# Performance work log

Measured on AMD Instinct MI355X. Metric: run time of the kernel, lower is better.

The kernel has to match this reference:

```python
"""Hybrid parallel-head-group backbone for a diffusion / flow-matching generator.

Inputs : x (BATCH, SEQ, D_MODEL) noisy latent tokens on a GRID_W-wide grid,
         c (BATCH, D_MODEL) conditioning vector, ctx (BATCH, CTX_LEN, D_MODEL)
         context tokens (un-noised prefix), c_ctx (D_MODEL,) constant context
         conditioning vector, plus all per-layer weights stacked over DEPTH.
Output : (BATCH, SEQ, D_MODEL) latent stream after DEPTH layers.
Each layer: adaLN-modulated input -> ONE combined input projection whose columns
are split among four head groups (MLA attention, chunked spatial-gating MLP,
multi-scale pooling, 2-D Fourier mixing) -> concatenation -> ONE output
projection -> DeepNorm post-LN residual; then adaLN-modulated SwiGLU FFN with
DeepNorm post-LN residual. Context tokens use the same weights, c_ctx
modulation, and read only context tokens.
"""
import jax, jax.numpy as jnp
from jax import lax


D_MODEL = 1024
BATCH = 8
SEQ = 2048
DEPTH = 4

GRID_W = 64
CTX_LEN = 256
N_HEADS = 8
QK_NOPE = 64
QK_ROPE = 32
V_DIM = 64
Q_LORA = 256
KV_LORA = 128
ROPE_BASE = 10000.0
Q_BLOCK = 128
SGU_DIM = 256
SGU_HEADS = 4
CHUNK = 128
POOL_DIM = 256
POOL_WINDOWS = (2, 4, 8, 16)
N_POOL = len(POOL_WINDOWS)
POOL_GDIM = POOL_DIM // N_POOL
FOURIER_DIM = 256
FOURIER_HEADS = 4
ATTN_DIM = N_HEADS * V_DIM
MIX_DIM = ATTN_DIM + SGU_DIM + POOL_DIM + FOURIER_DIM
OFF_Q = 0
OFF_KV = OFF_Q + Q_LORA
OFF_KR = OFF_KV + KV_LORA
OFF_SGU = OFF_KR + QK_ROPE
OFF_POOL = OFF_SGU + 2 * SGU_DIM
OFF_FOURIER = OFF_POOL + POOL_DIM
IN_DIM = OFF_FOURIER + FOURIER_DIM
D_FF = ((8 * D_MODEL + 3 * 256 - 1) // (3 * 256)) * 256
LN_EPS = 1e-6
DEEPNORM_ALPHA = (2.0 * DEPTH) ** 0.25
DEEPNORM_BETA = (8.0 * DEPTH) ** -0.25


def layer_norm(x, g, b):
    xf = x.astype(jnp.float32)
    mu = jnp.mean(xf, axis=-1, keepdims=True)
    var = jnp.mean(jnp.square(xf - mu), axis=-1, keepdims=True)
    return ((xf - mu) * lax.rsqrt(var + LN_EPS)).astype(x.dtype) * g + b


def rms_norm(x, g):
    xf = x.astype(jnp.float32)
    return (xf * lax.rsqrt(jnp.mean(jnp.square(xf), axis=-1, keepdims=True) + LN_EPS)).astype(x.dtype) * g


def axial_rope_angles(length):
    rows = length // GRID_W
    row = jnp.repeat(jnp.arange(rows), GRID_W).astype(jnp.float32)
    col = jnp.tile(jnp.arange(GRID_W), rows).astype(jnp.float32)
    n_freq = QK_ROPE // 4
    inv_freq = ROPE_BASE ** (-jnp.arange(n_freq, dtype=jnp.float32) / n_freq)
    return row[:, None] * inv_freq, col[:, None] * inv_freq


def rotate(x, ang):
    k = x.shape[-1] // 2
    x1, x2 = x[..., :k], x[..., k:]
    cos = jnp.cos(ang)[None, :, None, :].astype(x.dtype)
    sin = jnp.sin(ang)[None, :, None, :].astype(x.dtype)
    return jnp.concatenate([x1 * cos - x2 * sin, x1 * sin + x2 * cos], axis=-1)


def axial_rope(x, angles):
    ang_r, ang_c = angles
    half = x.shape[-1] // 2
    return jnp.concatenate([rotate(x[..., :half], ang_r), rotate(x[..., half:], ang_c)], axis=-1)


def mla_qkv(proj, q_norm, w_uq, kv_norm, w_uk, w_uv, angles):
    B, L, _ = proj.shape
    cq = rms_norm(proj[..., OFF_Q:OFF_KV], q_norm)
    ckv = rms_norm(proj[..., OFF_KV:OFF_KR], kv_norm)
    k_rope = proj[..., OFF_KR:OFF_SGU][:, :, None, :]
    q = (cq @ w_uq).reshape(B, L, N_HEADS, QK_NOPE + QK_ROPE)
    k_nope = (ckv @ w_uk).reshape(B, L, N_HEADS, QK_NOPE)
    v = (ckv @ w_uv).reshape(B, L, N_HEADS, V_DIM)
    q_nope, q_rope = q[..., :QK_NOPE], q[..., QK_NOPE:]
    if angles is not None:
        q_rope = axial_rope(q_rope, angles)
        k_rope = axial_rope(k_rope, angles)
    q = jnp.concatenate([q_nope, q_rope], axis=-1)
    k = jnp.concatenate([k_nope, jnp.broadcast_to(k_rope, (B, L, N_HEADS, QK_ROPE))], axis=-1)
    return q, k, v


def attend(q, k, v):
    s = jnp.einsum('bqhd,bkhd->bhqk', q, k).astype(jnp.float32) * (QK_NOPE + QK_ROPE) ** -0.5
    p = jax.nn.softmax(s, axis=-1).astype(v.dtype)
    return jnp.einsum('bhqk,bkhd->bqhd', p, v)


def blocked_attend(q, k, v):
    B, L, H, d = q.shape
    nb = L // Q_BLOCK
    qb = q.reshape(B, nb, Q_BLOCK, H, d).transpose(1, 0, 2, 3, 4)
    ob = lax.map(lambda qi: attend(qi, k, v), qb)
    return ob.transpose(1, 0, 2, 3, 4).reshape(B, L, H * V_DIM)


def spatial_gating(uv, g, b, w_s, b_s):
    B, L, _ = uv.shape
    u, v = uv[..., :SGU_DIM], uv[..., SGU_DIM:]
    v = layer_norm(v, g, b).reshape(B, L // CHUNK, CHUNK, SGU_HEADS, SGU_DIM // SGU_HEADS)
    mixed = jnp.einsum('gpq,bnqgc->bnpgc', w_s, v) + b_s.T[:, :, None]
    return u * mixed.reshape(B, L, SGU_DIM)


def multiscale_pool(p, w_pool, pool_scale):
    B, L, _ = p.shape
    cs = jnp.concatenate([jnp.zeros((B, 1, POOL_DIM), jnp.float32),
                          jnp.cumsum(p.astype(jnp.float32), axis=1)], axis=1)
    t = jnp.arange(L)
    outs = []
    for gi, w in enumerate(POOL_WINDOWS):
        lo = jnp.clip(t - w // 2, 0, L)
        hi = jnp.clip(t + w // 2, 0, L)
        seg = cs[:, :, gi * POOL_GDIM:(gi + 1) * POOL_GDIM]
        mean = (seg[:, hi] - seg[:, lo]) / (hi - lo).astype(jnp.float32)[None, :, None]
        tok = p[..., gi * POOL_GDIM:(gi + 1) * POOL_GDIM]
        outs.append((mean.astype(p.dtype) - tok) @ w_pool[gi])
    return jnp.concatenate(outs, axis=-1) * pool_scale


def fourier_mix(f, w_f):
    B, L, _ = f.shape
    fh = f.astype(jnp.float32).reshape(B, L, FOURIER_HEADS, FOURIER_DIM // FOURIER_HEADS)
    spec = jnp.fft.fft2(fh, axes=(1, 3), norm='ortho').real
    return spec.astype(f.dtype).reshape(B, L, FOURIER_DIM) @ w_f


def local_mixers(proj, sgu_g, sgu_b, w_s, b_s, w_pool, pool_scale, w_f):
    return jnp.concatenate([
        spatial_gating(proj[..., OFF_SGU:OFF_POOL], sgu_g, sgu_b, w_s, b_s),
        multiscale_pool(proj[..., OFF_POOL:OFF_FOURIER], w_pool, pool_scale),
        fourier_mix(proj[..., OFF_FOURIER:IN_DIM], w_f),
    ], axis=-1)


def residual_tail(x, mix, g1, sh2, sc2, g2, w_out, ln1g, ln1b, w1, w3, w2, ln2g, ln2b):
    x = layer_norm(DEEPNORM_ALPHA * x + g1 * (mix @ w_out), ln1g, ln1b)
    h = x * (1.0 + sc2) + sh2
    ffn = (jax.nn.silu(h @ w1) * (h @ w3)) @ w2
    return layer_norm(DEEPNORM_ALPHA * x + g2 * ffn, ln2g, ln2b)


def setup_inputs(seed: int = 0) -> dict:
    key = jax.random.key(seed)
    ks = jax.random.split(key, 32)
    f32 = jnp.float32

    def nrm(k, shape, scale):
        return jax.random.normal(k, shape, f32) * scale

    def gain(k, shape):
        return 1.0 + 0.02 * jax.random.normal(k, shape, f32)

    beta = DEEPNORM_BETA
    return {
        'x': nrm(ks[0], (BATCH, SEQ, D_MODEL), 1.0),
        'c': nrm(ks[1], (BATCH, D_MODEL), 1.0),
        'ctx': nrm(ks[2], (BATCH, CTX_LEN, D_MODEL), 1.0),
        'c_ctx': nrm(ks[3], (D_MODEL,), 1.0),
        'w_mod': nrm(ks[4], (DEPTH, D_MODEL, 6 * D_MODEL), 0.5 * D_MODEL ** -0.5),
        'b_mod': nrm(ks[5], (DEPTH, 6 * D_MODEL), 0.02),
        'w_in': nrm(ks[6], (DEPTH, D_MODEL, IN_DIM), D_MODEL ** -0.5),
        'q_norm': gain(ks[7], (DEPTH, Q_LORA)),
        'w_uq': nrm(ks[8], (DEPTH, Q_LORA, N_HEADS * (QK_NOPE + QK_ROPE)), Q_LORA ** -0.5),
        'kv_norm': gain(ks[9], (DEPTH, KV_LORA)),
        'w_uk': nrm(ks[10], (DEPTH, KV_LORA, N_HEADS * QK_NOPE), KV_LORA ** -0.5),
        'w_uv': nrm(ks[11], (DEPTH, KV_LORA, N_HEADS * V_DIM), KV_LORA ** -0.5),
        'sgu_ln_g': gain(ks[12], (DEPTH, SGU_DIM)),
        'sgu_ln_b': nrm(ks[13], (DEPTH, SGU_DIM), 0.02),
        'w_spatial': nrm(ks[14], (DEPTH, SGU_HEADS, CHUNK, CHUNK), CHUNK ** -0.5),
        'b_spatial': gain(ks[15], (DEPTH, SGU_HEADS, CHUNK)),
        'w_pool': nrm(ks[16], (DEPTH, N_POOL, POOL_GDIM, POOL_GDIM), POOL_GDIM ** -0.5),
        'pool_scale': gain(ks[17], (DEPTH, POOL_DIM)),
        'w_fourier': nrm(ks[18], (DEPTH, FOURIER_DIM, FOURIER_DIM), FOURIER_DIM ** -0.5),
        'w_out': nrm(ks[19], (DEPTH, MIX_DIM, D_MODEL), beta * MIX_DIM ** -0.5),
        'ln1_g': gain(ks[20], (DEPTH, D_MODEL)),
        'ln1_b': nrm(ks[21], (DEPTH, D_MODEL), 0.02),
        'w_ffn1': nrm(ks[22], (DEPTH, D_MODEL, D_FF), D_MODEL ** -0.5),
        'w_ffn3': nrm(ks[23], (DEPTH, D_MODEL, D_FF), D_MODEL ** -0.5),
        'w_ffn2': nrm(ks[24], (DEPTH, D_FF, D_MODEL), beta * D_FF ** -0.5),
        'ln2_g': gain(ks[25], (DEPTH, D_MODEL)),
        'ln2_b': nrm(ks[26], (DEPTH, D_MODEL), 0.02),
    }


def reference(x, c, ctx, c_ctx, w_mod, b_mod, w_in, q_norm, w_uq, kv_norm, w_uk, w_uv,
              sgu_ln_g, sgu_ln_b, w_spatial, b_spatial, w_pool, pool_scale, w_fourier,
              w_out, ln1_g, ln1_b, w_ffn1, w_ffn3, w_ffn2, ln2_g, ln2_b):
    B, L, _ = x.shape
    angles = axial_rope_angles(L)
    silu_c = jax.nn.silu(c)
    silu_cc = jax.nn.silu(c_ctx)
    x_ctx = ctx
    for l in range(DEPTH):
        last = l == DEPTH - 1
        mod = silu_c @ w_mod[l] + b_mod[l]
        sh1, sc1, g1, sh2, sc2, g2 = [m[:, None, :] for m in jnp.split(mod, 6, axis=-1)]
        mod_c = silu_cc @ w_mod[l] + b_mod[l]
        sh1c, sc1c, g1c, sh2c, sc2c, g2c = jnp.split(mod_c, 6, axis=-1)

        h = x * (1.0 + sc1) + sh1
        h_c = x_ctx * (1.0 + sc1c) + sh1c
        proj = h @ w_in[l]
        proj_c = h_c @ w_in[l]

        q, k, v = mla_qkv(proj, q_norm[l], w_uq[l], kv_norm[l], w_uk[l], w_uv[l], angles)
        q_c, k_c, v_c = mla_qkv(proj_c, q_norm[l], w_uq[l], kv_norm[l], w_uk[l], w_uv[l], None)

        attn = blocked_attend(q, jnp.concatenate([k_c, k], axis=1), jnp.concatenate([v_c, v], axis=1))
        mix = jnp.concatenate([attn, local_mixers(proj, sgu_ln_g[l], sgu_ln_b[l], w_spatial[l], b_spatial[l],
                                                  w_pool[l], pool_scale[l], w_fourier[l])], axis=-1)
        x_new = residual_tail(x, mix, g1, sh2, sc2, g2, w_out[l], ln1_g[l], ln1_b[l],
                              w_ffn1[l], w_ffn3[l], w_ffn2[l], ln2_g[l], ln2_b[l])

        if not last:
            attn_c = attend(q_c, k_c, v_c).reshape(B, x_ctx.shape[1], ATTN_DIM)
            mix_c = jnp.concatenate([attn_c, local_mixers(proj_c, sgu_ln_g[l], sgu_ln_b[l], w_spatial[l],
                                                          b_spatial[l], w_pool[l], pool_scale[l],
                                                          w_fourier[l])], axis=-1)
            x_ctx = residual_tail(x_ctx, mix_c, g1c, sh2c, sc2c, g2c, w_out[l], ln1_g[l], ln1_b[l],
                                  w_ffn1[l], w_ffn3[l], w_ffn2[l], ln2_g[l], ln2_b[l])
        x = x_new
    return x
```

## Files before the change

### kernel.hip

```cpp
#include <hip/hip_runtime.h>
#include <hip/hip_cooperative_groups.h>
#include <cstdio>
#include <cstdint>
namespace cg = cooperative_groups;
__device__ __forceinline__ int otid() { int t = threadIdx.x; asm volatile("" : "+v"(t)); return t; }
namespace pg8 {
#define PG8_LAS __attribute__((address_space(3)))
typedef unsigned short bf16_t;
typedef short bf16x8 __attribute__((ext_vector_type(8)));
typedef float f32x4 __attribute__((ext_vector_type(4)));
typedef unsigned u32x4 __attribute__((ext_vector_type(4)));
constexpr int BM = 256, BK = 64, HALF = 128, HTB = HALF * BK * 2  , STAGE_BYTES = 8 * HTB, NXCD = 8, WGM = 8;

__host__ __device__ __forceinline__ int lds_byte(int r, int c) { const int st = (r >> 4) * 2 + (c >> 5), rr = r & 15, cc = c & 31, ob = rr * 64 + cc * 2; return st * 1024 + (ob ^ (((ob >> 9) & 1) << 5)); }
__host__ __device__ __forceinline__ void stage_rc(int b, int& R, int& C) { const int st = b / 1024, sb = b % 1024, swz = sb ^ (((sb >> 9) & 1) << 5); R = (st >> 1) * 16 + swz / 64; C = (st & 1) * 32 + (swz % 64) / 2; }
__host__ __device__ __forceinline__ int perm32(int rho) { const int n = rho >> 4, i = rho & 15; return 8 * (i >> 2) + 4 * n + (i & 3); }

struct Unit { int pm, pn; };
struct Gemm { const bf16_t* A; const bf16_t* Bt; int M, N; };

struct StaticOrder {
    int nM, nN, nwg, G, c;
    __host__ __device__ void init(int M, int N, int G_, int c_) { nM = M / BM; nN = N / BM; nwg = nM * nN; G = G_; c = c_; }
    __host__ __device__ bool next(int i, Unit& u) const {
// ... 69 lines not shown
            const char* a1 = cA + (size_t)(t + 1) * kstep;
            const char* a2 = last ? nA : cA + (size_t)(t + 2) * kstep; const char* b2 = last ? nB : cB + (size_t)(t + 2) * kstep;
            const char* a3 = a2 + kstep; const char* b3 = b2 + kstep;
            if (last && has_next) S.a_ready(nxt);
            if constexpr (SP2) {
            PG8_LDB(B0, 0, 0); PG8_LDB(B1, 0, 1); PG8_SCHED; PG8_LDA(At, 0, 0); PG8_STAGE(PG8_SA(1, 1), a1 + hstepA, voffA);
            PG8_WAIT_V(8); PG8_WAIT_L(0); PG8_BAR; PG8_MMA(0, 0, At, B0); PG8_MMA(0, 1, At, B1); PG8_BAR; PG8_SCHED;
            PG8_LDA(At, 0, 1); PG8_STAGE(PG8_SB(0, 0), b2, voffB); PG8_STAGE(PG8_SB(0, 1), b2 + hstepB, voffB); PG8_STAGE(PG8_SA(0, 0), a2, voffA);
            PG8_WAIT_V(8); PG8_WAIT_L(0); PG8_BAR; PG8_MMA(1, 0, At, B0); PG8_MMA(1, 1, At, B1); PG8_BAR; PG8_SCHED;
            PG8_LDB(B0, 1, 0); PG8_LDB(B1, 1, 1); PG8_SCHED; PG8_LDA(At, 1, 0); PG8_STAGE(PG8_SA(0, 1), a2 + hstepA, voffA);
            PG8_WAIT_V(8); PG8_WAIT_L(0); PG8_BAR; PG8_MMA(0, 0, At, B0); PG8_MMA(0, 1, At, B1); PG8_BAR; PG8_SCHED;
            PG8_LDA(At, 1, 1); PG8_STAGE(PG8_SB(1, 0), b3, voffB); PG8_STAGE(PG8_SB(1, 1), b3 + hstepB, voffB); PG8_STAGE(PG8_SA(1, 0), a3, voffA);
            PG8_WAIT_V(8); PG8_WAIT_L(0); PG8_BAR; PG8_MMA(1, 0, At, B0); PG8_MMA(1, 1, At, B1); PG8_BAR; PG8_SCHED;
            } else {
            PG8_LDB(B0, 0, 0); PG8_SCHED; PG8_LDA(At, 0, 0); PG8_STAGE(PG8_SA(1, 1), a1 + hstepA, voffA);
            PG8_WAIT_L(8); PG8_BAR; PG8_WAIT_L(0); PG8_MMA(0, 0, At, B0); PG8_BAR; PG8_SCHED;
            PG8_LDB(B1, 0, 1); PG8_STAGE(PG8_SB(0, 0), b2, voffB);
            PG8_BAR; PG8_WAIT_L(0); PG8_MMA(0, 1, At, B1); PG8_BAR;
            PG8_LDA(At, 0, 1); PG8_STAGE(PG8_SA(0, 0), a2, voffA);
            PG8_BAR; PG8_WAIT_L(0); PG8_MMA(1, 0, At, B0); PG8_BAR; PG8_SCHED;
            PG8_STAGE(PG8_SB(0, 1), b2 + hstepB, voffB);
            PG8_WAIT_V(6); PG8_BAR; PG8_MMA(1, 1, At, B1); PG8_BAR;
            PG8_LDB(B0, 1, 0); PG8_SCHED; PG8_LDA(At, 1, 0); PG8_STAGE(PG8_SA(0, 1), a2 + hstepA, voffA);
            PG8_WAIT_L(8); PG8_BAR; PG8_WAIT_L(0); PG8_MMA(0, 0, At, B0); PG8_BAR; PG8_SCHED;
            PG8_LDB(B1, 1, 1); PG8_STAGE(PG8_SB(1, 0), b3, voffB);
            PG8_BAR; PG8_WAIT_L(0); PG8_MMA(0, 1, At, B1); PG8_BAR;
            PG8_LDA(At, 1, 1); PG8_STAGE(PG8_SA(1, 0), a3, voffA);
            PG8_BAR; PG8_WAIT_L(0); PG8_MMA(1, 0, At, B0); PG8_BAR; PG8_SCHED;
            PG8_STAGE(PG8_SB(1, 1), b3 + hstepB, voffB);
            PG8_WAIT_V(6); PG8_BAR; PG8_MMA(1, 1, At, B1); PG8_BAR;
            }
        }
        if constexpr (ALIGN_EPI) { if (wr == 0) PG8_BAR; }
        if constexpr (!Epi::AFTER_DRAIN) { int fr2 = fr, fq2 = fq; asm volatile("" : "+v"(fr2), "+v"(fq2));
            E(acc, cur, wr, wc, fr2, fq2); S.done(cur); }
        if (!has_next) break;
#pragma unroll
        for (int a = 0; a < 2; ++a)
#pragma unroll
            for (int b = 0; b < 2; ++b)
#pragma unroll
                for (int m = 0; m < 4; ++m)
#pragma unroll
                    for (int n = 0; n < 2; ++n) acc[a][b][m][n] = (f32x4){zf, zf, zf, zf};
        cur = nxt; cA = nA; cB = nB; ++ui;
        if constexpr (ALIGN_EPI) { if (wr == 1) PG8_BAR; }
    }
    PG8_WAIT_V(0);
    if constexpr (!ALIGN_EPI) { if (wr == 0) PG8_BAR; }
    PG8_BAR;
    if constexpr (Epi::AFTER_DRAIN) { E.fused(acc, cur, wr, wc, fr, fq, lds, wid, lane); S.done(cur); }
#undef PG8_SA
#undef PG8_SB
#undef PG8_STAGE
#undef PG8_LDA
#undef PG8_LDB
#undef PG8_MMA
#undef PG8_WAIT_V
#undef PG8_WAIT_L
#undef PG8_BAR
#undef PG8_SCHED
}
}

#define LAS __attribute__((address_space(3)))
typedef unsigned short bf16;
typedef float f32x2 __attribute__((ext_vector_type(2)));
// ... 28 lines not shown
constexpr int PO_KR = 384, PO_SU = 416, PO_SV = 672, PO_POOL = 928, PO_F = 1184, IN_DIM = 1440;
constexpr float LN_EPS = 1e-6f;
constexpr float ALPHA = 1.6817928305074290f;
constexpr float QSCALE = 0.10206207261596575f * 1.4426950408889634f;

constexpr size_t WS_XRES = 0;
constexpr size_t WS_HA   = WS_XRES + (size_t)MTOK * DM * 4;
constexpr size_t WS_PROJ = WS_HA + (size_t)MTOK * DM * 2;
constexpr size_t WS_QLAT = WS_PROJ + (size_t)MTOK * NPROJ * 2;
constexpr size_t WS_QCTX = WS_QLAT + (size_t)64 * SEQ * 96 * 2;
constexpr size_t WS_K    = WS_QCTX + (size_t)64 * CTXL * 96 * 2;
constexpr size_t WS_VT   = WS_K + (size_t)64 * NKEY * 96 * 2;
constexpr size_t WS_U    = WS_PROJ;
static_assert((size_t)MTOK * DFF * 2 <= WS_VT - WS_PROJ, "U overlay");
constexpr size_t WS_GTL  = WS_VT + (size_t)64 * 64 * NKEY * 2;
constexpr size_t WS_GTC  = WS_GTL + (size_t)2048 * 4096 * 2;
constexpr size_t WS_MIX  = WS_GTC + (size_t)2048 * 512 * 2;
constexpr size_t WS_WIN  = WS_MIX + (size_t)MTOK * MIXD * 2;
constexpr size_t WS_WQK  = WS_WIN + (size_t)1536 * 1024 * 2;
constexpr size_t WS_WV   = WS_WQK + (size_t)1280 * 384 * 2;
constexpr size_t WS_WF   = WS_WV + (size_t)512 * 384 * 2;
constexpr size_t WS_WOUT = WS_WF + (size_t)512 * 256 * 2;
constexpr size_t WS_W13  = WS_WOUT + (size_t)1024 * 1280 * 2;
constexpr size_t WS_W2   = WS_W13 + (size_t)5632 * 1024 * 2;
constexpr size_t WS_WPOOL= WS_W2 + (size_t)1024 * 2816 * 2;
constexpr size_t WS_WS   = WS_WPOOL + (size_t)4 * 64 * 64 * 2;
constexpr size_t WS_CSL  = WS_WS + (size_t)4 * 128 * 128 * 2;
constexpr size_t WS_CSC  = WS_CSL + (size_t)2048 * 4096 * 2;
constexpr size_t WS_MOD  = WS_CSC + (size_t)256 * 512 * 2;
constexpr size_t WS_ROPE = WS_MOD + (size_t)4 * 9 * 6144 * 4;
constexpr size_t WS_STQ  = WS_ROPE + (size_t)2048 * 32 * 4;
constexpr size_t WS_STKV = WS_STQ + (size_t)MTOK * 4 * 4;
constexpr size_t WS_ST   = WS_STKV + (size_t)MTOK * 4 * 4;
constexpr size_t WS_CTL  = WS_ST + (size_t)MTOK * 2 * 4;
constexpr size_t CTL_BYTES = 16384;
constexpr size_t WS_END  = WS_CTL + CTL_BYTES;
constexpr int MISC_OFF = 139264;

constexpr int LDS_BYTES = 147456;

struct Params { const float* in[27]; float* out; unsigned char* ws; int ph_lo, ph_hi; };
DI const float* inp(const Params& p, int i) { asm volatile("" : "+s"(i)); return p.in[i]; }
DI unsigned char* wsp(const Params& p) { unsigned char* w = p.ws; asm volatile("" : "+s"(w)); return w; }

#define XB_TMO      128
#define XB_XCNT(j)  (256  + 64 * (j))
#define XB_XSUB(j)  (1280 + 64 * (j))
#define XB_XGEN(j)  (2304 + 64 * (j))
#define XB_TOP      3328
#define XB_TOPGEN   3392
#define XCD_BAR_WORDS 3456
#define XB_SPIN_CAP (1u << 18)

__device__ __forceinline__ unsigned xb_ld(unsigned* p)              { return __hip_atomic_load(p, __ATOMIC_RELAXED, __HIP_MEMORY_SCOPE_AGENT); }
__device__ __forceinline__ unsigned xb_add(unsigned* p, unsigned v) { return __hip_atomic_fetch_add(p, v, __ATOMIC_RELAXED, __HIP_MEMORY_SCOPE_AGENT); }
__device__ __forceinline__ unsigned xb_xcc_id() { return (unsigned)__builtin_amdgcn_s_getreg((3 << 11) | 20) & 0xFu; }
#define XB_SPIN(cond, bar) do { unsigned _sp = 0; while (cond) { __builtin_amdgcn_s_sleep(1); \
    if ((++_sp & 255u) == 0u) { if (xb_ld(&(bar)[XB_TMO])) break; if (_sp > XB_SPIN_CAP) { atomicAdd(&(bar)[XB_TMO], 1u); break; } } } } while (0)

struct XcdBarrier {
    unsigned* bar; unsigned x;
    volatile LAS unsigned* st;
};

__device__ __forceinline__ XcdBarrier xcd_barrier_post(unsigned* bar, volatile LAS unsigned* st) {
    XcdBarrier b; b.bar = bar; b.x = xb_xcc_id(); b.st = st;
    if (threadIdx.x == 0) (void)xb_add(&bar[XB_XCNT(b.x)], 1u);
    return b;
// ... 241 lines not shown
    DI void done(const pg8::Unit&) const {}
};
constexpr int CW_GCTX = 3584;
struct SchedG {
    int c; unsigned* cnt;
    DI bool next(int i, pg8::Unit& u) const {
        int L;
        if (c < 224) { L = c + 224 * i; if (L >= 1456) return false; }
        else { if (i >= 4) return false; L = 1456 + (c - 224) + 32 * i; }
        if (L < 176) { u.pm = 64 + (L & 7); u.pn = L >> 3; }
        else StaticOrderT<NLAT, 2 * DFF>::map(L - 176, u);
        return true;
    }
    DI void a_ready(const pg8::Unit&) const {}
    DI void done(const pg8::Unit& u) const {
        if (u.pm >= 64) {
            asm volatile("s_waitcnt vmcnt(0)" ::: "memory");
            __syncthreads();
            if (otid() == 0) { __builtin_amdgcn_fence(__ATOMIC_RELEASE, "agent"); asm volatile("s_waitcnt vmcnt(0)" ::: "memory"); (void)xb_add(cnt, 1u); }
        }
    }
};
constexpr int CW_ECTX = 3648;
DI void publish_block(unsigned* cnt) {
    asm volatile("s_waitcnt vmcnt(0)" ::: "memory");
    __syncthreads();
    if (otid() == 0) { __builtin_amdgcn_fence(__ATOMIC_RELEASE, "agent"); asm volatile("s_waitcnt vmcnt(0)" ::: "memory"); (void)xb_add(cnt, 1u); }
}
template <int M, int N> struct StaticOrderSig {
    int G, c; unsigned* cnt;
    DI bool next(int i, pg8::Unit& u) const { const int L = i * G + c; if (L >= StaticOrderT<M, N>::nwg) return false; StaticOrderT<M, N>::map(L, u); return true; }
    DI void a_ready(const pg8::Unit&) const {}
    DI void done(const pg8::Unit&) const { publish_block(cnt); }
};
struct SchedHC {
    int c; unsigned* cnt; unsigned target;
    DI bool next(int i, pg8::Unit& u) const { if (i > 0 || c < 224 || c >= 256) return false; const int k = c - 224; u.pm = k & 7; u.pn = k >> 3; return true; }
    DI void a_ready(const pg8::Unit&) const {
        if (otid() == 0) { unsigned sp = 0; while (xb_ld(cnt) < target) { __builtin_amdgcn_s_sleep(1); if (++sp > (1u << 22)) break; }
            __builtin_amdgcn_fence(__ATOMIC_ACQUIRE, "agent"); asm volatile("s_waitcnt vmcnt(0)" ::: "memory"); }
        __syncthreads();
    }
    DI void done(const pg8::Unit&) const {}
};
template <int LDA, int LDB, int KDIM, class Sched, class Epi> DI void run_gemm_s(LAS unsigned char* lds, const bf16* A, const bf16* Bt, int M, int N, const Sched& S, const Epi& E) {
    pg8::Gemm g{A, Bt, M, N};
    pg8::gemm_phase<Epi, Sched, true, true, LDA, LDB, KDIM>(lds, g, S, E);
    __syncthreads();
}
template <int LDA, int LDB, int KDIM, int M, int N, class Epi> DI void run_gemm(LAS unsigned char* lds, const bf16* A, const bf16* Bt, int G, int c, const Epi& E) {
    pg8::Gemm g{A, Bt, M, N};
    StaticOrderT<M, N> S; S.G = G; S.c = c;
    pg8::gemm_phase<Epi, StaticOrderT<M, N>, true, true, LDA, LDB, KDIM>(lds, g, S, E);
    __syncthreads();
}

template <int NR> DI void row_pass_n(const float* const (&src)[NR], const float* lg, const float* lb, float* const (&dstx)[NR], bf16* const (&dsth)[NR],
                                     const float* const (&sc)[NR], const float* const (&sh)[NR], float* const (&stat)[NR], bool has_stat, bool has_x, bool has_h, int lane) {
    f32x4 v[NR][4]; float s[NR];
#pragma unroll
    for (int r = 0; r < NR; ++r) { const f32x4* xr = (const f32x4*)src[r] + lane; s[r] = 0.f;
#pragma unroll
        for (int j = 0; j < 4; ++j) { v[r][j] = xr[64 * j]; } }
    if (lg) {
#pragma unroll
        for (int r = 0; r < NR; ++r)
// ... 442 lines not shown
            b2.y = pk2(o1[4 * i4 + 2] * c0 + mg[(16 + 4 * i4 + 2) * 64] * c1, o1[4 * i4 + 3] * c0 + mg[(16 + 4 * i4 + 3) * 64] * c1);
            *(u32x2*)(orow + 8 * i4 + 4 * hh) = a; *(u32x2*)(orow + 32 + 8 * i4 + 4 * hh) = b2;
        }
    }
    __syncthreads();
}

DI void attn_any(const Params& p, int item, LAS unsigned char* lds) {
    unsigned char* ws = wsp(p);
    const bool isl = item < 1024;
    const int bh = isl ? (item >> 4) : ((item - 1024) >> 1), qb = isl ? (item & 15) : ((item - 1024) & 1), b = bh >> 3, h = bh & 7;
    const bf16* Qp = isl ? (const bf16*)(ws + WS_QLAT) + ((size_t)bh * SEQ + qb * 128) * 96 : (const bf16*)(ws + WS_QCTX) + ((size_t)bh * CTXL + qb * 128) * 96;
    const bf16* Kp = (const bf16*)(ws + WS_K) + (size_t)bh * NKEY * 96;
    const bf16* Vtp = (const bf16*)(ws + WS_VT) + (size_t)bh * 64 * NKEY;
    bf16* outp = (bf16*)(ws + WS_MIX) + (size_t)(isl ? (b * SEQ + qb * 128) : (NLAT + b * CTXL + qb * 128)) * MIXD + h * 64;
    attn_item(Qp, Kp, Vtp, isl ? NKEY : CTXL, outp, lds);
    if (!isl) publish_block((unsigned*)(ws + WS_CTL) + CW_ECTX);
}

#ifndef PROBE_REP_SUB
#define PROBE_REP_SUB -1
#endif
#ifndef PROBE_SYNCS
#define PROBE_SYNCS 0
#endif
constexpr int NSUB = 13 + (PROBE_REP_SUB >= 0 ? 1 : 0), NSTEP = 2 + NSUB * DEPTH;
__global__ void __launch_bounds__(512, 2) mk_fwd(Params p) {
    extern __shared__ __attribute__((aligned(16))) unsigned char lds_raw[];
    LAS unsigned char* lds = (LAS unsigned char*)lds_raw;
    cg::grid_group grid = cg::this_grid();
    volatile LAS unsigned* MISC = (volatile LAS unsigned*)(lds + MISC_OFF);
    if (threadIdx.x < 4) MISC[threadIdx.x] = 0u;
    __syncthreads();
    const XcdBarrier xbar = xcd_barrier_post((unsigned*)(p.ws + WS_CTL), MISC);
    if (p.ph_lo < 0) grid.sync();
    for (int st = __builtin_amdgcn_readfirstlane(p.ph_lo); st < __builtin_amdgcn_readfirstlane(p.ph_hi); st = __builtin_amdgcn_readfirstlane(st + 1)) {
        int G = gridDim.x, bid = blockIdx.x; asm volatile("" : "+s"(G), "+s"(bid));
        const int vcu = (G % 8 == 0) ? (bid % 8) * (G / 8) + bid / 8 : bid;
        const int ngw = G * 8, gthreads = G * 512;
        const int tid = otid(), lane = tid & 63, wave = tid >> 6, gw = bid * 8 + wave, gtid = bid * 512 + tid;
        const int l = (st - 1) / NSUB, subx = (st - 1) - l * NSUB, sub = (st == 0) ? 100 : (st == NSTEP - 1) ? 101 : ((PROBE_REP_SUB >= 0 && subx > PROBE_REP_SUB) ? subx - 1 : subx);
        const bool need_sync = !(sub == 3 || sub == 4 || sub == 5 || sub == 7 || sub == 8 || sub == 100);
        if (st > __builtin_amdgcn_readfirstlane(p.ph_lo) && need_sync) xcd_barrier(xbar);
        unsigned char* ws = wsp(p);
        float* XRES = (float*)(ws + WS_XRES); bf16* HA = (bf16*)(ws + WS_HA); bf16* PROJ = (bf16*)(ws + WS_PROJ);
        bf16* MIX = (bf16*)(ws + WS_MIX); bf16* U = (bf16*)(ws + WS_U);
        const float* MOD = (const float*)(ws + WS_MOD);
        float* STQ = (float*)(ws + WS_STQ); float* STKV = (float*)(ws + WS_STKV);
        const bool last = (l == DEPTH - 1);
        const int Mtail = last ? NLAT : MTOK;
        const float* modl = MOD + (size_t)l * 9 * 6144;
        if (PROBE_SYNCS > 0 && sub == 101) { for (int i = 0; i < PROBE_SYNCS; ++i) xcd_barrier(xbar); }
        switch (sub) {
        case 100: phase_prologue(p, lds, G, bid); break;
        case 101: {
            rows_phase(p, 2, NLAT, inp(p, 25) + (DEPTH - 1) * DM, inp(p, 26) + (DEPTH - 1) * DM, modl, 0, 0, gw, ngw, lane);
        } break;
        case 0: {
            const float* lg = (l == 0) ? nullptr : inp(p, 25) + (l - 1) * DM; const float* lb = (l == 0) ? nullptr : inp(p, 26) + (l - 1) * DM;
            rows_phase(p, l == 0 ? 0 : 1, MTOK, lg, lb, modl, 1024, 0, gw, ngw, lane);
            phase_convert(p, l, lds, gw, ngw, lane, gtid, gthreads);
        } break;
        case 1: {
            EpiProj E{PROJ, STQ, STKV};
            run_gemm<DM, DM, DM, MTOK, NPROJ>(lds, HA, (const bf16*)(ws + WS_WIN), G, bid, E);
        } break;
        case 2: {
            EpiQK E{(bf16*)(ws + WS_QLAT), (bf16*)(ws + WS_QCTX), (bf16*)(ws + WS_K), STQ, STKV, (const float*)(ws + WS_ROPE)};
            run_gemm<NPROJ, 384, 384, MTOK, 1280>(lds, PROJ, (const bf16*)(ws + WS_WQK), G, bid, E);
        } break;
        case 3: {
            EpiVt E{(bf16*)(ws + WS_VT), STKV};
            run_gemm<384, NPROJ, 384, 512, MTOK>(lds, (const bf16*)(ws + WS_WV), PROJ, G, (bid + G - 104) % G, E);
        } break;
        case 4: {
            EpiGt E{(bf16*)(ws + WS_GTL), (bf16*)(ws + WS_GTC)};
            run_gemm<256, NPROJ, 256, 512, MTOK>(lds, (const bf16*)(ws + WS_WF), PROJ + PO_F, G, (bid + G - 104) % G, E);
        } break;
        case 5: {
            int first, cnt;
            if (G == 256) { if (bid < 104) { first = bid * 5; cnt = 5; } else if (bid < 248) { first = 520 + (bid - 104) * 4; cnt = 4; } else { first = 1096 + (bid - 248) * 7; cnt = 7; } }
            else { first = bid; cnt = (1152 - bid + G - 1) / G; }
            for (int k = 0; k < cnt; ++k) { const int it = (G == 256) ? first + k : first + k * G;
                if (it < 576) sgu_item(p, l, it >> 2, it & 3, lds); else pool_item(p, l, (it - 576) >> 2, (it - 576) & 3, lds); }
            krope_items(p, gtid, gthreads);
        } break;
        case 6: {
            EpiDft E{MIX, 0, SEQ};
            run_gemm<4096, 4096, 4096, 2048, 2048>(lds, (const bf16*)(ws + WS_CSL), (const bf16*)(ws + WS_GTL), G, vcu, E);
        } break;
        case 7: {
            if (!last) { EpiDft E{MIX, NLAT, CTXL};
              StaticOrderSig<256, 2048> S{G, (vcu + G - 64) % G, (unsigned*)(ws + WS_CTL) + CW_ECTX};
              run_gemm_s<512, 512, 512>(lds, (const bf16*)(ws + WS_CSC), (const bf16*)(ws + WS_GTC), 256, 2048, S, E); }
        } break;
        case 8: {
            if (G == 256) {
                int first, cnt, citem = -1;
                if (vcu < 64) { first = 2 * vcu; cnt = 2; } else if (vcu < 72) { first = 128 + 5 * (vcu - 64); cnt = 5; }
                else if (vcu < 104) { first = 168 + 3 * (vcu - 72); cnt = 3; } else { first = 264 + 5 * (vcu - 104); cnt = 5; if (!last && vcu < 232) citem = 1024 + (vcu - 104); }
                if (citem >= 0) attn_any(p, citem, lds);
                for (int k = 0; k < cnt; ++k) attn_any(p, first + k, lds);
                if (!last) {
                    SchedHC S{vcu + 152, (unsigned*)(ws + WS_CTL) + CW_ECTX, 136u * (unsigned)(l + 1)};
                    EpiRes E2{(l == 0) ? inp(p, 2) : XRES + (size_t)NLAT * DM, XRES + (size_t)NLAT * DM, (const float*)(ws + WS_ST) + 2 * NLAT, (l == 0) ? nullptr : inp(p, 25) + (l - 1) * DM, (l == 0) ? nullptr : inp(p, 26) + (l - 1) * DM, modl, 2048, 64};
                    run_gemm_s<MIXD, MIXD, MIXD>(lds, MIX + (size_t)NLAT * MIXD, (const bf16*)(ws + WS_WOUT), NCTX, DM, S, E2);
                }
            } else {
                for (int it = vcu; it < (last ? 1024 : 1152); it += G) attn_any(p, it, lds);
            }
        } break;
        case 9: {
            EpiRes E{(l == 0) ? inp(p, 0) : XRES, XRES, (const float*)(ws + WS_ST), (l == 0) ? nullptr : inp(p, 25) + (l - 1) * DM, (l == 0) ? nullptr : inp(p, 26) + (l - 1) * DM, modl, 2048, 0};
            if (last || G == 256) run_gemm<MIXD, MIXD, MIXD, NLAT, DM>(lds, MIX, (const bf16*)(ws + WS_WOUT), G, bid, E);
            else run_gemm<MIXD, MIXD, MIXD, MTOK, DM>(lds, MIX, (const bf16*)(ws + WS_WOUT), G, bid, E);
        } break;
        case 10: {
            rows_phase(p, 1, Mtail, inp(p, 20) + l * DM, inp(p, 21) + l * DM, modl, 4096, 3072, gw, ngw, lane);
        } break;
        case 11: {
            EpiSwiglu E{U};
            if (last || G != 256) {
                if (last) run_gemm<DM, DM, DM, NLAT, 2 * DFF>(lds, HA, (const bf16*)(ws + WS_W13), G, bid, E);
                else run_gemm<DM, DM, DM, MTOK, 2 * DFF>(lds, HA, (const bf16*)(ws + WS_W13), G, bid, E);
            } else {
                unsigned* cnt = (unsigned*)(ws + WS_CTL) + CW_GCTX;
                { SchedG S{bid, cnt}; run_gemm_s<DM, DM, DM>(lds, HA, (const bf16*)(ws + WS_W13), MTOK, 2 * DFF, S, E); }
                { SchedHC S{bid, cnt, 176u * (unsigned)(l + 1)}; EpiRes E2{XRES + (size_t)NLAT * DM, XRES + (size_t)NLAT * DM, (const float*)(ws + WS_ST) + 2 * NLAT, inp(p, 20) + l * DM, inp(p, 21) + l * DM, modl, 5120, 64};
                  run_gemm_s<DFF, DFF, DFF>(lds, U + (size_t)NLAT * DFF, (const bf16*)(ws + WS_W2), NCTX, DM, S, E2); }
            }
        } break;
        case 12: {
            EpiRes E{XRES, XRES, (const float*)(ws + WS_ST), inp(p, 20) + l * DM, inp(p, 21) + l * DM, modl, 5120, 0};
            if (last || G == 256) run_gemm<DFF, DFF, DFF, NLAT, DM>(lds, U, (const bf16*)(ws + WS_W2), G, bid, E);
            else run_gemm<DFF, DFF, DFF, MTOK, DM>(lds, U, (const bf16*)(ws + WS_W2), G, bid, E);
        } break;
        }
        __syncthreads();
    }
}

#ifndef MK_SPLIT
#define MK_SPLIT 0
#endif
extern "C" void kernel_launch(void* const* d_in, const int* in_sizes, int n_in, void* d_out, int out_size, void* d_ws, size_t ws_size, hipStream_t stream) {
    static int grid = 0;
    if (grid == 0) {
        if (n_in != 27 || out_size != NLAT * DM || ws_size < WS_END) { fprintf(stderr, "kernel_launch: unexpected shapes / workspace (%d inputs, out %d, ws %zu < %zu)\n", n_in, out_size, ws_size, (size_t)WS_END); grid = -1; return; }
        int dev = 0, cus = 0, per_cu = 0;
        hipGetDevice(&dev);
        hipDeviceGetAttribute(&cus, hipDeviceAttributeMultiprocessorCount, dev);
        hipFuncSetAttribute((const void*)mk_fwd, hipFuncAttributeMaxDynamicSharedMemorySize, LDS_BYTES);
        hipOccupancyMaxActiveBlocksPerMultiprocessor(&per_cu, (const void*)mk_fwd, 512, LDS_BYTES);
        if (per_cu < 1) { fprintf(stderr, "kernel_launch: occupancy query reports %d blocks per CU\n", per_cu); per_cu = 1; }
        grid = cus >= 256 ? 256 : cus;
        (void)hipGetLastError();
    }
    if (grid < 0) return;
    if (hipMemsetAsync((char*)d_ws + WS_CTL, 0, CTL_BYTES, stream) != hipSuccess) { fprintf(stderr, "kernel_launch: memset failed\n"); return; }
    Params p{};
    for (int i = 0; i < 27; ++i) p.in[i] = (const float*)d_in[i];
    p.out = (float*)d_out; p.ws = (unsigned char*)d_ws;
#if MK_SPLIT
    for (int ph = 0; ph < NSTEP; ++ph) {
        p.ph_lo = ph; p.ph_hi = ph + 1;
        void* args[] = {&p};
        hipError_t e = hipLaunchCooperativeKernel((const void*)mk_fwd, dim3(grid), dim3(512), args, LDS_BYTES, stream);
        if (e != hipSuccess) { fprintf(stderr, "cooperative launch failed: %s\n", hipGetErrorString(e)); return; }
// ... 9 lines not shown
```

Baseline: 3.289 ms.

## Fuse post-LN row statistics and next adaLN into residual GEMM epilogue

Adds an epilogue for the output-projection and FFN-down GEMMs that computes the residual and partial row mean/variance per tile. The four column tiles of a row panel exchange their partials through global scratch with a per-panel counter wait. Each tile then applies the LayerNorm plus the next adaLN modulation and writes HA, or the final output. This lets the separate rows_phase passes and several grid-wide barriers be skipped on the 256-block path, at the cost of inter-block spin waits that need all four tiles of a panel to be co-resident, plus extra epilogue register pressure.

New measurement: 3.251 ms. Within noise of the previous version (-1.2%).

```diff
diff --git a/kernel.hip b/kernel.hip
--- a/kernel.hip
+++ b/kernel.hip
@@ -125,7 +125,7 @@
             }
         }
         if constexpr (ALIGN_EPI) { if (wr == 0) PG8_BAR; }
-        if constexpr (!Epi::AFTER_DRAIN) { int fr2 = fr, fq2 = fq; asm volatile("" : "+v"(fr2), "+v"(fq2));
+        if constexpr (!Epi::AFTER_DRAIN) { const int t2 = otid(); int fr2 = t2 & 15, fq2 = (t2 >> 4) & 3;
             E(acc, cur, wr, wc, fr2, fq2); S.done(cur); }
         if (!has_next) break;
 #pragma unroll
@@ -220,8 +220,10 @@
 constexpr size_t WS_STQ  = WS_ROPE + (size_t)2048 * 32 * 4;
 constexpr size_t WS_STKV = WS_STQ + (size_t)MTOK * 4 * 4;
 constexpr size_t WS_ST   = WS_STKV + (size_t)MTOK * 4 * 4;
-constexpr size_t WS_CTL  = WS_ST + (size_t)MTOK * 2 * 4;
-constexpr size_t CTL_BYTES = 16384;
+constexpr size_t WS_XBE  = WS_ST + (size_t)MTOK * 2 * 4;
+constexpr size_t WS_XBH  = WS_XBE + (size_t)72 * 256 * 4 * 8;
+constexpr size_t WS_CTL  = WS_XBH + (size_t)72 * 256 * 4 * 8;
+constexpr size_t CTL_BYTES = 32768;
 constexpr size_t WS_END  = WS_CTL + CTL_BYTES;
 constexpr int MISC_OFF = 139264;
 
@@ -529,6 +531,113 @@
     DI bool next(int i, pg8::Unit& u) const { const int L = i * G + c; if (L >= StaticOrderT<M, N>::nwg) return false; StaticOrderT<M, N>::map(L, u); return true; }
     DI void a_ready(const pg8::Unit&) const {}
     DI void done(const pg8::Unit&) const { publish_block(cnt); }
+};
+constexpr int CW_QUAD_E = 4096, CW_QUAD_H = 4096 + 72 * 16;
+DI void quad_wait(unsigned* cnt, unsigned target) {
+    publish_block(cnt);
+    if (otid() == 0) { unsigned sp = 0; while (xb_ld(cnt) < target) { __builtin_amdgcn_s_sleep(1); if (++sp > (1u << 22)) break; }
+        __builtin_amdgcn_fence(__ATOMIC_ACQUIRE, "agent"); asm volatile("s_waitcnt vmcnt(0)" ::: "memory"); }
+    __syncthreads();
+}
+struct EpiResLN {
+    static constexpr bool PERM = true, AFTER_DRAIN = false;
+    const Params& p; int l, kind  , ctx  ; bool lastl; LAS unsigned char* lds;
+    DI void operator()(const A4 (&acc)[2][2][4][2], const pg8::Unit& u, int wr, int wc, int fr, int fq) const {
+        unsigned char* ws = wsp(p);
+        const int roff = ctx ? NLAT : 0, pm_off = ctx ? 64 : 0;
+        float* XRESp = (float*)(ws + WS_XRES) + (size_t)roff * DM; float* STp = (float*)(ws + WS_ST) + 2 * roff; bf16* HAp = (bf16*)(ws + WS_HA) + (size_t)roff * DM;
+        const float* modl = (const float*)(ws + WS_MOD) + (size_t)l * 9 * 6144;
+        const float* Xin = (kind == 0 && l == 0) ? (ctx ? inp(p, 2) : inp(p, 0)) : XRESp; float* Xout = XRESp; const float* STin = STp; float* STout = STp;
+        const float* lg = (kind == 0) ? (l == 0 ? nullptr : inp(p, 25) + (l - 1) * DM) : inp(p, 20) + l * DM;
+        const float* lb = (kind == 0) ? (l == 0 ? nullptr : inp(p, 26) + (l - 1) * DM) : inp(p, 21) + l * DM;
+        const int goff = (kind == 0) ? 2048 : 5120;
+        const float* lg2 = (kind == 0) ? inp(p, 20) + l * DM : inp(p, 25) + l * DM; const float* lb2 = (kind == 0) ? inp(p, 21) + l * DM : inp(p, 26) + l * DM;
+        const bool to_out = (kind == 1) && lastl;
+        bf16* HAo = to_out ? nullptr : HAp; float* OUTo = to_out ? p.out : nullptr;
+        const float* mod2 = (kind == 0 || lastl) ? modl : modl + 9 * 6144; const int sc_off = (kind == 0) ? 4096 : 1024, sh_off = (kind == 0) ? 3072 : 0;
+        float* XB = (float*)(ws + (kind == 0 ? WS_XBE : WS_XBH)); unsigned* cnt = (unsigned*)(ws + WS_CTL) + (kind == 0 ? CW_QUAD_E : CW_QUAD_H); const unsigned target = 4u * (unsigned)(l + 1);
+        const int urow0 = u.pm * 256 + wr * 64, ucol0 = u.pn * 256 + wc * 32, col0 = ucol0 + 8 * fq;
+        const unsigned loff = (unsigned)(fr * DM + 8 * fq);
+        const int bidx = (u.pm + pm_off < 64) ? ((u.pm + pm_off) >> 3) : 8;
+        const float* gp = modl + bidx * 6144 + goff + col0;
+        const bool has_ln = lg != nullptr;
+        A4 y[2][2][4][2];
+#define EPR_UROW(q) (urow0 + ((q) >> 2) * 128 + ((q) & 3) * 16)
+#define EPR_ROW(q) (EPR_UROW(q) + fr)
+#pragma unroll
+        for (int bj = 0; bj < 2; ++bj) {
+            const f32x4 g0 = *(const f32x4*)(gp + bj * 128), g1 = *(const f32x4*)(gp + bj * 128 + 4);
+            f32x4 ga0 = (f32x4){ALPHA, ALPHA, ALPHA, ALPHA}, ga1 = ga0, be0 = (f32x4){0.f, 0.f, 0.f, 0.f}, be1 = be0;
+            if (has_ln) { ga0 = *(const f32x4*)(lg + col0 + bj * 128) * ALPHA; ga1 = *(const f32x4*)(lg + col0 + bj * 128 + 4) * ALPHA;
+                          be0 = *(const f32x4*)(lb + col0 + bj * 128) * ALPHA; be1 = *(const f32x4*)(lb + col0 + bj * 128 + 4) * ALPHA; }
+#pragma unroll
+            for (int q = 0; q < 8; ++q) {
+                const float* rin = Xin + ((size_t)EPR_UROW(q) * DM + ucol0 + bj * 128) + loff; float* rout = Xout + ((size_t)EPR_UROW(q) * DM + ucol0 + bj * 128) + loff;
+                const f32x4 x0 = *(const f32x4*)rin, x1 = *(const f32x4*)(rin + 4);
+                f32x2 st = (f32x2){0.f, 1.f}; if (has_ln) st = *(const f32x2*)(STin + 2 * EPR_ROW(q));
+                const f32x4 y0 = (x0 - st[0]) * st[1] * ga0 + be0 + g0 * acc[q >> 2][bj][q & 3][0];
+                const f32x4 y1 = (x1 - st[0]) * st[1] * ga1 + be1 + g1 * acc[q >> 2][bj][q & 3][1];
+                y[q >> 2][bj][q & 3][0] = y0; y[q >> 2][bj][q & 3][1] = y1;
+                *(f32x4*)rout = y0; *(f32x4*)(rout + 4) = y1;
+            }
+        }
+        LAS f32x2* P = (LAS f32x2*)(lds + 131072);
+        LAS f32x2* S2 = (LAS f32x2*)(lds + MISC_OFF + 512);
+#pragma unroll
+        for (int q = 0; q < 8; ++q) {
+            const int ai = q >> 2, m = q & 3;
+            float s = 0.f;
+#pragma unroll
+            for (int bj = 0; bj < 2; ++bj)
+#pragma unroll
+                for (int n = 0; n < 2; ++n) { const A4 v = y[ai][bj][m][n]; s += (v[0] + v[1]) + (v[2] + v[3]); }
+            s += shx(s, 16); s += shx(s, 32);
+            const float mw = s * (1.f / 64.f); float qq = 0.f;
+#pragma unroll
+            for (int bj = 0; bj < 2; ++bj)
+#pragma unroll
+                for (int n = 0; n < 2; ++n) { const A4 d = y[ai][bj][m][n] - mw; qq += (d[0] * d[0] + d[1] * d[1]) + (d[2] * d[2] + d[3] * d[3]); }
+            qq += shx(qq, 16); qq += shx(qq, 32);
+            if (fq == 0) P[(ai * 128 + wr * 64 + m * 16 + fr) * 4 + wc] = (f32x2){mw, qq};
+        }
+        __syncthreads();
+        const int t = otid(), panel = u.pm + pm_off;
+        f32x2* xb = (f32x2*)XB + ((size_t)panel * 256) * 4;
+        if (t < 256) {
+            const f32x2 a = P[t * 4], b = P[t * 4 + 1], c = P[t * 4 + 2], d = P[t * 4 + 3];
+            const float mb = (a[0] + b[0] + c[0] + d[0]) * 0.25f;
+            const float m2 = (a[1] + b[1] + c[1] + d[1]) + 64.f * ((a[0] - mb) * (a[0] - mb) + (b[0] - mb) * (b[0] - mb) + (c[0] - mb) * (c[0] - mb) + (d[0] - mb) * (d[0] - mb));
+            xb[t * 4 + u.pn] = (f32x2){mb, m2};
+        }
+        quad_wait(cnt + 16 * panel, target);
+        if (t < 256) {
+            const f32x2 a = xb[t * 4], b = xb[t * 4 + 1], c = xb[t * 4 + 2], d = xb[t * 4 + 3];
+            const float mean = (a[0] + b[0] + c[0] + d[0]) * 0.25f;
+            const float m2 = (a[1] + b[1] + c[1] + d[1]) + 256.f * ((a[0] - mean) * (a[0] - mean) + (b[0] - mean) * (b[0] - mean) + (c[0] - mean) * (c[0] - mean) + (d[0] - mean) * (d[0] - mean));
+            const f32x2 st = (f32x2){mean, rsqrtf(m2 * (1.f / DM) + LN_EPS)};
+            S2[t] = st;
+            if (u.pn == 0) *(f32x2*)(STout + 2 * (u.pm * 256 + t)) = st;
+        }
+        __syncthreads();
+        const float* mp = mod2 + bidx * 6144 + col0;
+#pragma unroll
+        for (int bj = 0; bj < 2; ++bj) {
+            const f32x4 l0 = *(const f32x4*)(lg2 + col0 + bj * 128), l1 = *(const f32x4*)(lg2 + col0 + bj * 128 + 4);
+            const f32x4 b0 = *(const f32x4*)(lb2 + col0 + bj * 128), b1 = *(const f32x4*)(lb2 + col0 + bj * 128 + 4);
+            f32x4 sc0 = (f32x4){0.f, 0.f, 0.f, 0.f}, sc1 = sc0, sh0 = sc0, sh1 = sc0;
+            if (HAo) { sc0 = *(const f32x4*)(mp + sc_off + bj * 128); sc1 = *(const f32x4*)(mp + sc_off + bj * 128 + 4); sh0 = *(const f32x4*)(mp + sh_off + bj * 128); sh1 = *(const f32x4*)(mp + sh_off + bj * 128 + 4); }
+#pragma unroll
+            for (int q = 0; q < 8; ++q) {
+                const f32x2 st = S2[(q >> 2) * 128 + wr * 64 + (q & 3) * 16 + fr];
+                const f32x4 x0 = (y[q >> 2][bj][q & 3][0] - st[0]) * st[1] * l0 + b0, x1 = (y[q >> 2][bj][q & 3][1] - st[0]) * st[1] * l1 + b1;
+                if (HAo) *(u32x4*)(HAo + ((size_t)EPR_UROW(q) * DM + ucol0 + bj * 128) + loff) = pack8(x0 * (sc0 + 1.f) + sh0, x1 * (sc1 + 1.f) + sh1);
+                else { float* o = OUTo + ((size_t)EPR_UROW(q) * DM + ucol0 + bj * 128) + loff; *(f32x4*)o = x0; *(f32x4*)(o + 4) = x1; }
+            }
+        }
+#undef EPR_ROW
+#undef EPR_UROW
+        __syncthreads();
+    }
 };
 struct SchedHC {
     int c; unsigned* cnt; unsigned target;
@@ -1037,16 +1146,18 @@
     volatile LAS unsigned* MISC = (volatile LAS unsigned*)(lds + MISC_OFF);
     if (threadIdx.x < 4) MISC[threadIdx.x] = 0u;
     __syncthreads();
-    const XcdBarrier xbar = xcd_barrier_post((unsigned*)(p.ws + WS_CTL), MISC);
-    if (p.ph_lo < 0) grid.sync();
-    for (int st = __builtin_amdgcn_readfirstlane(p.ph_lo); st < __builtin_amdgcn_readfirstlane(p.ph_hi); st = __builtin_amdgcn_readfirstlane(st + 1)) {
+    (void)xcd_barrier_post((unsigned*)(p.ws + WS_CTL), MISC);
+    if (p.in[1] == nullptr) grid.sync();
+    int st0 = p.ph_lo; asm volatile("" : "+s"(st0));
+    for (int st = st0; ; st = __builtin_amdgcn_readfirstlane(st + 1)) {
+        int ph_hi = p.ph_hi, ph_lo = p.ph_lo; asm volatile("" : "+s"(ph_hi), "+s"(ph_lo));
+        if (st >= ph_hi) break;
         int G = gridDim.x, bid = blockIdx.x; asm volatile("" : "+s"(G), "+s"(bid));
         const int vcu = (G % 8 == 0) ? (bid % 8) * (G / 8) + bid / 8 : bid;
         const int ngw = G * 8, gthreads = G * 512;
-        const int tid = otid(), lane = tid & 63, wave = tid >> 6, gw = bid * 8 + wave, gtid = bid * 512 + tid;
         const int l = (st - 1) / NSUB, subx = (st - 1) - l * NSUB, sub = (st == 0) ? 100 : (st == NSTEP - 1) ? 101 : ((PROBE_REP_SUB >= 0 && subx > PROBE_REP_SUB) ? subx - 1 : subx);
-        const bool need_sync = !(sub == 3 || sub == 4 || sub == 5 || sub == 7 || sub == 8 || sub == 100);
-        if (st > __builtin_amdgcn_readfirstlane(p.ph_lo) && need_sync) xcd_barrier(xbar);
+        const bool need_sync = !(sub == 3 || sub == 4 || sub == 5 || sub == 7 || sub == 8 || sub == 100 || ((sub == 10 || sub == 101) && gridDim.x == 256));
+        if (st > ph_lo && need_sync) { XcdBarrier xb2; xb2.bar = (unsigned*)(wsp(p) + WS_CTL); xb2.x = xb_xcc_id(); xb2.st = (volatile LAS unsigned*)(lds + MISC_OFF); xcd_barrier(xb2); }
         unsigned char* ws = wsp(p);
         float* XRES = (float*)(ws + WS_XRES); bf16* HA = (bf16*)(ws + WS_HA); bf16* PROJ = (bf16*)(ws + WS_PROJ);
         bf16* MIX = (bf16*)(ws + WS_MIX); bf16* U = (bf16*)(ws + WS_U);
@@ -1055,15 +1166,17 @@
         const bool last = (l == DEPTH - 1);
         const int Mtail = last ? NLAT : MTOK;
         const float* modl = MOD + (size_t)l * 9 * 6144;
-        if (PROBE_SYNCS > 0 && sub == 101) { for (int i = 0; i < PROBE_SYNCS; ++i) xcd_barrier(xbar); }
+
         switch (sub) {
         case 100: phase_prologue(p, lds, G, bid); break;
         case 101: {
-            rows_phase(p, 2, NLAT, inp(p, 25) + (DEPTH - 1) * DM, inp(p, 26) + (DEPTH - 1) * DM, modl, 0, 0, gw, ngw, lane);
+            const int tid = otid(), lane = tid & 63, gw = bid * 8 + (tid >> 6), gtid = bid * 512 + tid; (void)lane; (void)gw; (void)gtid;
+            if (G != 256) rows_phase(p, 2, NLAT, inp(p, 25) + (DEPTH - 1) * DM, inp(p, 26) + (DEPTH - 1) * DM, modl, 0, 0, gw, ngw, lane);
         } break;
         case 0: {
+            const int tid = otid(), lane = tid & 63, gw = bid * 8 + (tid >> 6), gtid = bid * 512 + tid; (void)lane; (void)gw; (void)gtid;
             const float* lg = (l == 0) ? nullptr : inp(p, 25) + (l - 1) * DM; const float* lb = (l == 0) ? nullptr : inp(p, 26) + (l - 1) * DM;
-            rows_phase(p, l == 0 ? 0 : 1, MTOK, lg, lb, modl, 1024, 0, gw, ngw, lane);
+            if (l == 0 || G != 256) rows_phase(p, l == 0 ? 0 : 1, MTOK, lg, lb, modl, 1024, 0, gw, ngw, lane);
             phase_convert(p, l, lds, gw, ngw, lane, gtid, gthreads);
         } break;
         case 1: {
@@ -1083,6 +1196,7 @@
             run_gemm<256, NPROJ, 256, 512, MTOK>(lds, (const bf16*)(ws + WS_WF), PROJ + PO_F, G, (bid + G - 104) % G, E);
         } break;
         case 5: {
+            const int tid = otid(), lane = tid & 63, gw = bid * 8 + (tid >> 6), gtid = bid * 512 + tid; (void)lane; (void)gw; (void)gtid;
             int first, cnt;
             if (G == 256) { if (bid < 104) { first = bid * 5; cnt = 5; } else if (bid < 248) { first = 520 + (bid - 104) * 4; cnt = 4; } else { first = 1096 + (bid - 248) * 7; cnt = 7; } }
             else { first = bid; cnt = (1152 - bid + G - 1) / G; }
@@ -1108,7 +1222,7 @@
                 for (int k = 0; k < cnt; ++k) attn_any(p, first + k, lds);
                 if (!last) {
                     SchedHC S{vcu + 152, (unsigned*)(ws + WS_CTL) + CW_ECTX, 136u * (unsigned)(l + 1)};
-                    EpiRes E2{(l == 0) ? inp(p, 2) : XRES + (size_t)NLAT * DM, XRES + (size_t)NLAT * DM, (const float*)(ws + WS_ST) + 2 * NLAT, (l == 0) ? nullptr : inp(p, 25) + (l - 1) * DM, (l == 0) ? nullptr : inp(p, 26) + (l - 1) * DM, modl, 2048, 64};
+                    EpiResLN E2{p, l, 0, 1, last, lds};
                     run_gemm_s<MIXD, MIXD, MIXD>(lds, MIX + (size_t)NLAT * MIXD, (const bf16*)(ws + WS_WOUT), NCTX, DM, S, E2);
                 }
             } else {
@@ -1116,12 +1230,18 @@
             }
         } break;
         case 9: {
-            EpiRes E{(l == 0) ? inp(p, 0) : XRES, XRES, (const float*)(ws + WS_ST), (l == 0) ? nullptr : inp(p, 25) + (l - 1) * DM, (l == 0) ? nullptr : inp(p, 26) + (l - 1) * DM, modl, 2048, 0};
-            if (last || G == 256) run_gemm<MIXD, MIXD, MIXD, NLAT, DM>(lds, MIX, (const bf16*)(ws + WS_WOUT), G, bid, E);
-            else run_gemm<MIXD, MIXD, MIXD, MTOK, DM>(lds, MIX, (const bf16*)(ws + WS_WOUT), G, bid, E);
+            if (G == 256) {
+                EpiResLN E{p, l, 0, 0, last, lds};
+                run_gemm<MIXD, MIXD, MIXD, NLAT, DM>(lds, MIX, (const bf16*)(ws + WS_WOUT), G, bid, E);
+            } else {
+                EpiRes E{(l == 0) ? inp(p, 0) : XRES, XRES, (const float*)(ws + WS_ST), (l == 0) ? nullptr : inp(p, 25) + (l - 1) * DM, (l == 0) ? nullptr : inp(p, 26) + (l - 1) * DM, modl, 2048, 0};
+                if (last) run_gemm<MIXD, MIXD, MIXD, NLAT, DM>(lds, MIX, (const bf16*)(ws + WS_WOUT), G, bid, E);
+                else run_gemm<MIXD, MIXD, MIXD, MTOK, DM>(lds, MIX, (const bf16*)(ws + WS_WOUT), G, bid, E);
+            }
         } break;
         case 10: {
-            rows_phase(p, 1, Mtail, inp(p, 20) + l * DM, inp(p, 21) + l * DM, modl, 4096, 3072, gw, ngw, lane);
+            const int tid = otid(), lane = tid & 63, gw = bid * 8 + (tid >> 6), gtid = bid * 512 + tid; (void)lane; (void)gw; (void)gtid;
+            if (G != 256) rows_phase(p, 1, Mtail, inp(p, 20) + l * DM, inp(p, 21) + l * DM, modl, 4096, 3072, gw, ngw, lane);
         } break;
         case 11: {
             EpiSwiglu E{U};
@@ -1131,14 +1251,19 @@
             } else {
                 unsigned* cnt = (unsigned*)(ws + WS_CTL) + CW_GCTX;
                 { SchedG S{bid, cnt}; run_gemm_s<DM, DM, DM>(lds, HA, (const bf16*)(ws + WS_W13), MTOK, 2 * DFF, S, E); }
-                { SchedHC S{bid, cnt, 176u * (unsigned)(l + 1)}; EpiRes E2{XRES + (size_t)NLAT * DM, XRES + (size_t)NLAT * DM, (const float*)(ws + WS_ST) + 2 * NLAT, inp(p, 20) + l * DM, inp(p, 21) + l * DM, modl, 5120, 64};
+                { SchedHC S{bid, cnt, 176u * (unsigned)(l + 1)}; EpiResLN E2{p, l, 1, 1, last, lds};
                   run_gemm_s<DFF, DFF, DFF>(lds, U + (size_t)NLAT * DFF, (const bf16*)(ws + WS_W2), NCTX, DM, S, E2); }
             }
         } break;
         case 12: {
-            EpiRes E{XRES, XRES, (const float*)(ws + WS_ST), inp(p, 20) + l * DM, inp(p, 21) + l * DM, modl, 5120, 0};
-            if (last || G == 256) run_gemm<DFF, DFF, DFF, NLAT, DM>(lds, U, (const bf16*)(ws + WS_W2), G, bid, E);
-            else run_gemm<DFF, DFF, DFF, MTOK, DM>(lds, U, (const bf16*)(ws + WS_W2), G, bid, E);
+            if (G == 256) {
+                EpiResLN E{p, l, 1, 0, last, lds};
+                run_gemm<DFF, DFF, DFF, NLAT, DM>(lds, U, (const bf16*)(ws + WS_W2), G, bid, E);
+            } else {
+                EpiRes E{XRES, XRES, (const float*)(ws + WS_ST), inp(p, 20) + l * DM, inp(p, 21) + l * DM, modl, 5120, 0};
+                if (last) run_gemm<DFF, DFF, DFF, NLAT, DM>(lds, U, (const bf16*)(ws + WS_W2), G, bid, E);
+                else run_gemm<DFF, DFF, DFF, MTOK, DM>(lds, U, (const bf16*)(ws + WS_W2), G, bid, E);
+            }
         } break;
         }
         __syncthreads();
```
